# Performance work log

Hardware: AMD Instinct MI355X
Metric: run time of the kernel (lower is better)

The kernel has to match this reference:

```python
"""One inference step of a 4-layer hybrid streaming encoder trunk (chunk-causal, CHUNK = 64).

Every layer: adaLN(c)-modulated RMSNorm -> ONE combined input projection whose columns are split into
two parallel head groups: (A) multi-scale causal pooling mixer (4 channel groups, trailing windows
2/4/8/16) and (B) sliding-window grouped-query attention (window 128 rounded to 2 whole previous
chunks + own chunk, NoPE) with learned per-head attention sinks -> concat -> ONE output projection ->
adaLN-gated residual; then adaLN-modulated RMSNorm -> dense SwiGLU FFN -> gated residual.
Final RMSNorm.

Inputs:
  x_prompt   (BATCH, SEQ, D_MODEL)           first SEQ frames of new streams, positions 0..SEQ-1
  x_sample   (DEC_BATCH, DEC_SEQ, D_MODEL)   next frames of running streams, positions PAST_LEN..
  cache_pool (DEPTH, DEC_BATCH, POOL_HIST, POOL_WIDTH)            pooling-input rows PAST_LEN-15..PAST_LEN-1
  cache_k    (DEPTH, DEC_BATCH, WINDOW, N_KV_HEADS, HEAD_DIM)     K rows PAST_LEN-128..PAST_LEN-1
  cache_v    (DEPTH, DEC_BATCH, WINDOW, N_KV_HEADS, HEAD_DIM)     V rows PAST_LEN-128..PAST_LEN-1
  c_prompt (BATCH, D_MODEL), c_sample (DEC_BATCH, D_MODEL)  per-sequence conditioning vectors
  weights stacked on a leading DEPTH axis (shared by both request groups)
Returns the tuple
  (y_prompt    (BATCH, SEQ, D_MODEL),
   y_sample    (DEC_BATCH, DEC_SEQ, D_MODEL),
   pool_prompt (DEPTH, BATCH, POOL_HIST, POOL_WIDTH),
   k_prompt    (DEPTH, BATCH, WINDOW, N_KV_HEADS, HEAD_DIM),
   v_prompt    (DEPTH, BATCH, WINDOW, N_KV_HEADS, HEAD_DIM),
   pool_sample (DEPTH, DEC_BATCH, POOL_HIST, POOL_WIDTH),
   k_sample    (DEPTH, DEC_BATCH, WINDOW, N_KV_HEADS, HEAD_DIM),
   v_sample    (DEPTH, DEC_BATCH, WINDOW, N_KV_HEADS, HEAD_DIM))
where the *_prompt states are the rows the prompt leaves behind and the *_sample states are the
updated rolling buffers (newest rows after appending the DEC_SEQ new frames).
"""
import jax, jax.numpy as jnp
from jax import lax

D_MODEL = 1024
BATCH = 32
SEQ = 2048
DEPTH = 4
DEC_BATCH = 32
DEC_SEQ = 16
PAST_LEN = 4096

CHUNK = 64
MIX_WIDTH = D_MODEL
POOL_WIDTH = MIX_WIDTH // 2
POOL_WINDOWS = (2, 4, 8, 16)
N_POOL_GROUPS = len(POOL_WINDOWS)
POOL_GROUP = POOL_WIDTH // N_POOL_GROUPS
POOL_HIST = max(POOL_WINDOWS) - 1
HEAD_DIM = 64
ATTN_WIDTH = MIX_WIDTH - POOL_WIDTH
N_Q_HEADS = ATTN_WIDTH // HEAD_DIM
N_KV_HEADS = 2
GQA_GROUP = N_Q_HEADS // N_KV_HEADS
KV_WIDTH = N_KV_HEADS * HEAD_DIM
WINDOW = 128
WIN_CHUNKS = WINDOW // CHUNK
IN_WIDTH = POOL_WIDTH + ATTN_WIDTH + 2 * KV_WIDTH
D_FF = -(-8 * D_MODEL // (3 * 256)) * 256
EPS = 1e-6


def rmsnorm(x, g):
    xf = x.astype(jnp.float32)
    y = xf * lax.rsqrt(jnp.mean(xf * xf, axis=-1, keepdims=True) + EPS)
    return (y * g.astype(jnp.float32)).astype(x.dtype)


def multiscale_pool(u, hist, pos0, w_lin, scale):
    """u (B,T,P) pooling input at positions pos0..; hist (B,POOL_HIST,P) rows at pos0-15..pos0-1
    (zeros where the position is < 0). Trailing-window mean (cumulative-sum form, averaged over the
    frames that exist) minus the token, per-group linear map, per-channel scale."""
    B, T, P = u.shape
    z = jnp.concatenate([hist, u], axis=1).astype(jnp.float32)
    cs = jnp.concatenate([jnp.zeros((B, 1, P), jnp.float32), jnp.cumsum(z, axis=1)], axis=1)
    pos = pos0 + jnp.arange(T)
    means = []
    for g, w in enumerate(POOL_WINDOWS):
        sl = slice(g * POOL_GROUP, (g + 1) * POOL_GROUP)
        end = cs[:, POOL_HIST + 1:POOL_HIST + 1 + T, sl]
        start = cs[:, POOL_HIST + 1 - w:POOL_HIST + 1 - w + T, sl]
        cnt = jnp.minimum(pos + 1, w).astype(jnp.float32)[None, :, None]
        means.append((end - start) / cnt)
    d = (jnp.concatenate(means, axis=-1) - u.astype(jnp.float32)).astype(u.dtype)
    d = d.reshape(B, T, N_POOL_GROUPS, POOL_GROUP)
    y = jnp.einsum("btgc,gcd->btgd", d, w_lin).reshape(B, T, P)
    return y * scale


def sink_attention(q, k, v, mask, sinks):
    """q (..., Tq, KV, G, D), k/v (..., Tk, KV, D), mask broadcastable to (..., KV, G, Tq, Tk),
    sinks (KV, G): softmax over keys plus one learned sink logit per head (sink column dropped)."""
    s = jnp.einsum("...qhgd,...khd->...hgqk", q, k).astype(jnp.float32) * (HEAD_DIM ** -0.5)
    s = jnp.where(mask, s, -jnp.inf)
    sink = sinks.astype(jnp.float32)[:, :, None, None]
    m = jnp.maximum(jnp.max(s, axis=-1, keepdims=True), sink)
    p = jnp.exp(s - m)
    denom = jnp.sum(p, axis=-1, keepdims=True) + jnp.exp(sink - m)
    return jnp.einsum("...hgqk,...khd->...qhgd", (p / denom).astype(v.dtype), v)


def banded_window_attention(q, k, v, sinks):
    """Prompt path: query chunk c reads key chunks c-WIN_CHUNKS..c (banded blocks).
    q (B,T,N_Q_HEADS,D), k/v (B,T,KV,D) -> (B,T,ATTN_WIDTH)."""
    B, T = q.shape[:2]
    NC = T // CHUNK
    qb = q.reshape(B, NC, CHUNK, N_KV_HEADS, GQA_GROUP, HEAD_DIM)
    pad = ((0, 0), (WIN_CHUNKS * CHUNK, 0), (0, 0), (0, 0))
    kp = jnp.pad(k, pad).reshape(B, NC + WIN_CHUNKS, CHUNK, N_KV_HEADS, HEAD_DIM)
    vp = jnp.pad(v, pad).reshape(B, NC + WIN_CHUNKS, CHUNK, N_KV_HEADS, HEAD_DIM)
    kb = jnp.concatenate([kp[:, j:j + NC] for j in range(WIN_CHUNKS + 1)], axis=2)
    vb = jnp.concatenate([vp[:, j:j + NC] for j in range(WIN_CHUNKS + 1)], axis=2)
    kb_len = (WIN_CHUNKS + 1) * CHUNK
    key_chunk = jnp.arange(NC)[:, None] - WIN_CHUNKS + jnp.arange(kb_len)[None, :] // CHUNK
    mask = (key_chunk >= 0)[None, :, None, None, None, :]
    o = sink_attention(qb, kb, vb, mask, sinks)
    return o.reshape(B, T, ATTN_WIDTH)


def cached_window_attention(q, k_all, v_all, pos0, sinks):
    """Sample path: keys = WINDOW cached rows (positions pos0-WINDOW..pos0-1) + new rows."""
    B, T = q.shape[:2]
    qpos = pos0 + jnp.arange(T)
    kpos = pos0 - WINDOW + jnp.arange(WINDOW + T)
    qc = (qpos // CHUNK)[:, None]
    kc = (kpos // CHUNK)[None, :]
    mask = (kc <= qc) & (kc >= qc - WIN_CHUNKS) & (kpos[None, :] >= 0)
    qg = q.reshape(B, T, N_KV_HEADS, GQA_GROUP, HEAD_DIM)
    o = sink_attention(qg, k_all, v_all, mask, sinks)
    return o.reshape(B, T, ATTN_WIDTH)


def trunk_layer(x, c, hist_pool, hist_k, hist_v, pos0, w_ada, b_ada, g_mix, w_in, pool_w,
                pool_scale, sinks, w_out, g_ffn, w_gate_up, w_down):
    B, T, _ = x.shape
    mod = (jax.nn.silu(c) @ w_ada + b_ada)[:, None, :]
    sh1, sc1, ga1, sh2, sc2, ga2 = jnp.split(mod, 6, axis=-1)
    h = rmsnorm(x, g_mix) * (1 + sc1) + sh1
    proj = h @ w_in
    u, q, k, v = jnp.split(proj, [POOL_WIDTH, POOL_WIDTH + ATTN_WIDTH,
                                  POOL_WIDTH + ATTN_WIDTH + KV_WIDTH], axis=-1)
    q = q.reshape(B, T, N_Q_HEADS, HEAD_DIM)
    k = k.reshape(B, T, N_KV_HEADS, HEAD_DIM)
    v = v.reshape(B, T, N_KV_HEADS, HEAD_DIM)
    pool_out = multiscale_pool(u, hist_pool, pos0, pool_w, pool_scale)
    new_pool = jnp.concatenate([hist_pool, u], axis=1)[:, -POOL_HIST:]
    sk = sinks.reshape(N_KV_HEADS, GQA_GROUP)
    if hist_k is None:
        attn_out = banded_window_attention(q, k, v, sk)
        new_k, new_v = k[:, -WINDOW:], v[:, -WINDOW:]
    else:
        k_all = jnp.concatenate([hist_k, k], axis=1)
        v_all = jnp.concatenate([hist_v, v], axis=1)
        attn_out = cached_window_attention(q, k_all, v_all, pos0, sk)
        new_k, new_v = k_all[:, -WINDOW:], v_all[:, -WINDOW:]
    mix = jnp.concatenate([pool_out, attn_out], axis=-1) @ w_out
    x = x + ga1 * mix
    h = rmsnorm(x, g_ffn) * (1 + sc2) + sh2
    a, b = jnp.split(h @ w_gate_up, 2, axis=-1)
    x = x + ga2 * ((jax.nn.silu(a) * b) @ w_down)
    return x, new_pool, new_k, new_v


def setup_inputs(seed: int = 0) -> dict:
    key = jax.random.key(seed)
    ks = jax.random.split(key, 19)
    f32 = jnp.float32

    def nrm(k, shape, s):
        return jax.random.normal(k, shape, f32) * s

    return {
        "x_prompt": nrm(ks[0], (BATCH, SEQ, D_MODEL), 1.0),
        "x_sample": nrm(ks[1], (DEC_BATCH, DEC_SEQ, D_MODEL), 1.0),
        "cache_pool": nrm(ks[2], (DEPTH, DEC_BATCH, POOL_HIST, POOL_WIDTH), 1.0),
        "cache_k": nrm(ks[3], (DEPTH, DEC_BATCH, WINDOW, N_KV_HEADS, HEAD_DIM), 1.0),
        "cache_v": nrm(ks[4], (DEPTH, DEC_BATCH, WINDOW, N_KV_HEADS, HEAD_DIM), 1.0),
        "c_prompt": nrm(ks[5], (BATCH, D_MODEL), 1.0),
        "c_sample": nrm(ks[6], (DEC_BATCH, D_MODEL), 1.0),
        "w_ada": nrm(ks[7], (DEPTH, D_MODEL, 6 * D_MODEL), 0.5 * D_MODEL ** -0.5),
        "b_ada": nrm(ks[8], (DEPTH, 6 * D_MODEL), 0.02),
        "g_mix": 1.0 + nrm(ks[9], (DEPTH, D_MODEL), 0.02),
        "w_in": nrm(ks[10], (DEPTH, D_MODEL, IN_WIDTH), D_MODEL ** -0.5),
        "pool_w": nrm(ks[11], (DEPTH, N_POOL_GROUPS, POOL_GROUP, POOL_GROUP), POOL_GROUP ** -0.5),
        "pool_scale": 1.0 + nrm(ks[12], (DEPTH, POOL_WIDTH), 0.1),
        "sinks": nrm(ks[13], (DEPTH, N_Q_HEADS), 1.0),
        "w_out": nrm(ks[14], (DEPTH, MIX_WIDTH, D_MODEL), MIX_WIDTH ** -0.5),
        "g_ffn": 1.0 + nrm(ks[15], (DEPTH, D_MODEL), 0.02),
        "w_gate_up": nrm(ks[16], (DEPTH, D_MODEL, 2 * D_FF), D_MODEL ** -0.5),
        "w_down": nrm(ks[17], (DEPTH, D_FF, D_MODEL), D_FF ** -0.5),
        "g_final": 1.0 + nrm(ks[18], (D_MODEL,), 0.02),
    }


def reference(x_prompt, x_sample, cache_pool, cache_k, cache_v, c_prompt, c_sample, w_ada, b_ada,
              g_mix, w_in, pool_w, pool_scale, sinks, w_out, g_ffn, w_gate_up, w_down, g_final):
    xp, xs = x_prompt, x_sample
    zero_hist = jnp.zeros((xp.shape[0], POOL_HIST, POOL_WIDTH), xp.dtype)
    pool_p, k_p, v_p, pool_s, k_s, v_s = [], [], [], [], [], []
    for l in range(DEPTH):
        lw = (w_ada[l], b_ada[l], g_mix[l], w_in[l], pool_w[l], pool_scale[l], sinks[l],
              w_out[l], g_ffn[l], w_gate_up[l], w_down[l])
        xp, npool, nk, nv = trunk_layer(xp, c_prompt, zero_hist, None, None, 0, *lw)
        pool_p.append(npool); k_p.append(nk); v_p.append(nv)
        xs, npool, nk, nv = trunk_layer(xs, c_sample, cache_pool[l], cache_k[l], cache_v[l],
                                        PAST_LEN, *lw)
        pool_s.append(npool); k_s.append(nk); v_s.append(nv)
    y_prompt = rmsnorm(xp, g_final)
    y_sample = rmsnorm(xs, g_final)
    return (y_prompt, y_sample, jnp.stack(pool_p), jnp.stack(k_p), jnp.stack(v_p),
            jnp.stack(pool_s), jnp.stack(k_s), jnp.stack(v_s))
```

## Files before the change

### kernel.hip

```cpp
#include <hip/hip_runtime.h>
#include <hip/hip_cooperative_groups.h>
#include <cstdio>
#include <cstdint>
namespace cg = cooperative_groups;

constexpr int DM = 1024, NBP = 32, SEQ = 2048, DEPTH = 4, NBS = 32, DSEQ = 16;
constexpr int MP = NBP * SEQ, MS = NBS * DSEQ, MT = MP + MS;
constexpr int PW = 512, AW = 512, KVW = 128, INW = 1280, DFF = 2816, NGU = 2 * DFF, NSEQ = 64, WIN = 128, PH = 15;
constexpr float EPS = 1e-6f;
constexpr float QSCALE = 0.125f * 1.4426950408889634f;
constexpr float LOG2E = 1.4426950408889634f;
constexpr size_t O_YP = 0, O_YS = (size_t)MP * DM, O_POOLP = O_YS + (size_t)MS * DM, SZ_POOL = (size_t)DEPTH * 32 * PH * PW, SZ_KV = (size_t)DEPTH * 32 * WIN * KVW;
constexpr size_t O_KP = O_POOLP + SZ_POOL, O_VP = O_KP + SZ_KV, O_POOLS = O_VP + SZ_KV, O_KS = O_POOLS + SZ_POOL, O_VS = O_KS + SZ_KV, O_END = O_VS + SZ_KV;
constexpr size_t WS_WIN = 0, WS_WO = WS_WIN + (size_t)DEPTH * INW * DM * 2, WS_WGU = WS_WO + (size_t)DEPTH * DM * DM * 2, WS_WD = WS_WGU + (size_t)DEPTH * NGU * DM * 2;
constexpr size_t WS_MOD = WS_WD + (size_t)DEPTH * DM * DFF * 2, WS_BIN = WS_MOD + (size_t)DEPTH * NSEQ * 6 * DM * 4, WS_BGU = WS_BIN + (size_t)DEPTH * NSEQ * INW * 4;
constexpr size_t WS_RSS = WS_BGU + (size_t)DEPTH * NSEQ * NGU * 4, WS_XN = WS_RSS + (size_t)MT * 16 * 4, WS_U = WS_XN + (size_t)MT * DM * 2;
constexpr size_t WS_Q = WS_U + (size_t)MT * PW * 2, WS_K = WS_Q + (size_t)MT * AW * 2, WS_V = WS_K + (size_t)MT * KVW * 2, WS_MIX = WS_V + (size_t)MT * KVW * 2;
constexpr size_t WS_H = WS_U  , WS_END = WS_H + (size_t)MT * DFF * 2;
static_assert(WS_MIX + (size_t)MT * DM * 2 <= WS_END, "H overlay covers U..MIX");
constexpr size_t WS_CTL = (WS_END + 4095) / 4096 * 4096, CTL_BYTES = 16384;
constexpr size_t WS_TOTAL = WS_CTL + CTL_BYTES;
constexpr int LDS_BYTES = 147456, XB_LDS_OFF = 131072 + 1024, EPI_LDS_OFF = 131072 + 2048, EGU_LDS_OFF = EPI_LDS_OFF + 6144;

namespace pg8 {
// ... 470 lines not shown

__device__ __forceinline__ void phase0a(const Args& a, LAS unsigned char* lds, int tid, int lane, int wave, int cw = 16) {
    const int gw = blockIdx.x * 8 + wave, NGW = gridDim.x * 8, r = lane & 31, h = lane >> 5;
    LAS float* scr = (LAS float*)(lds + wave * 16384);
    float* mod = (float*)(a.ws + WS_MOD);
    bf16 *WinT = (bf16*)(a.ws + WS_WIN), *WoT = (bf16*)(a.ws + WS_WO), *WguT = (bf16*)(a.ws + WS_WGU), *WdT = (bf16*)(a.ws + WS_WD);
    constexpr int I_MOD = DEPTH * (6 * DM / 64), I_FOLD = DEPTH * 4 * 2 * (DM / 32);
    constexpr int T_IN = (DM / 64) * (INW / 64), T_OB = (512 / 64) * (DM / 64), T_GU = (DM / 64) * (NGU / 64), T_D = (DFF / 64) * (DM / 64), T_L = T_IN + T_OB + T_GU + T_D;
    constexpr int NITEMS = I_MOD + I_FOLD + DEPTH * T_L;
    for (int q = blockIdx.x; q < I_MOD; q += gridDim.x) {
        const int l = q / (6 * DM / 64), n0 = (q % (6 * DM / 64)) * 64;
        wg_sgemm64x2(lds, DM, LA_silu{a.c_prompt, a.c_sample}, LB_plain{a.w_ada + (size_t)l * DM * 6 * DM + n0, 6 * DM}, mod + (size_t)l * NSEQ * 6 * DM + n0, 6 * DM, a.b_ada + l * 6 * DM + n0, lane, wave);
    }
    LAS unsigned* ctr = (LAS unsigned*)(lds + XB_LDS_OFF) + cw;
    for (int it = grab(ctr, lane); it < NITEMS - I_MOD; it = grab(ctr, lane)) {
        int q = it; int ln = lane; asm volatile("" : "+v"(ln));
        if (q < I_FOLD) {
            const int nb = q % (DM / 32), half = (q / (DM / 32)) & 1, g = (q / (2 * DM / 32)) & 3, l = q / (8 * DM / 32), n0 = nb * 32;
            f32x16 c0, c1; sgemm64_1(0, 128, LA_rows{a.pool_w + ((size_t)(l * 4 + g) * 128 + half * 64) * 128, 128}, LB_scaled{a.w_out + ((size_t)l * DM + g * 128) * DM + n0, DM, a.pool_scale + l * PW + g * 128}, c0, c1, lane);
            bf16* wo = WoT + ((size_t)l * DM + n0 + r) * DM + g * 128 + half * 64 + 4 * h;
#pragma unroll
            for (int ig = 0; ig < 4; ++ig) { u32x2 w0, w1; w0.x = cvtpk(c0[4 * ig], c0[4 * ig + 1]); w0.y = cvtpk(c0[4 * ig + 2], c0[4 * ig + 3]); w1.x = cvtpk(c1[4 * ig], c1[4 * ig + 1]); w1.y = cvtpk(c1[4 * ig + 2], c1[4 * ig + 3]);
                *(u32x2*)(wo + 8 * ig) = w0; *(u32x2*)(wo + 32 + 8 * ig) = w1; }
            continue; }
        q -= I_FOLD;
        const int l = q / T_L; q -= l * T_L;
        if (q < T_IN) { const int kb = q / (INW / 64), nb = q % (INW / 64); transpose_item(a.w_in + ((size_t)l * DM + 64 * kb) * INW + 64 * nb, INW, WinT + (size_t)l * INW * DM, DM, 64 * nb, 64 * kb, scr, ln); continue; }
        q -= T_IN;
        if (q < T_OB) { const int kb = q / (DM / 64), nb = q % (DM / 64); transpose_item(a.w_out + ((size_t)l * DM + 512 + 64 * kb) * DM + 64 * nb, DM, WoT + (size_t)l * DM * DM, DM, 64 * nb, 512 + 64 * kb, scr, ln); continue; }
        q -= T_OB;
        if (q < T_GU) { const int kb = q / (NGU / 64), nb = q % (NGU / 64), o = 64 * nb, bj = o / DFF, rem = o - bj * DFF, orow = (rem >> 7) * 256 + bj * 128 + (rem & 127);
            transpose_item(a.w_gate_up + ((size_t)l * DM + 64 * kb) * NGU + o, NGU, WguT + (size_t)l * NGU * DM, DM, orow, 64 * kb, scr, ln); continue; }
        q -= T_GU;
        { const int kb = q / (DM / 64), nb = q % (DM / 64); transpose_item(a.w_down + ((size_t)l * DFF + 64 * kb) * DM + 64 * nb, DM, WdT + (size_t)l * DM * DFF, DFF, 64 * nb, 64 * kb, scr, ln); }
    }
    constexpr int CP4 = (WIN - DSEQ) * KVW / 4, NCP = DEPTH * 32 * 2 * CP4;
    for (int i = blockIdx.x * 512 + tid; i < NCP; i += gridDim.x * 512) {
        const int e = i % CP4, lb2 = i / CP4, kv = lb2 & 1, lb = lb2 >> 1;
        const f32x4 v = *(const f32x4*)((kv ? a.cache_v : a.cache_k) + ((size_t)lb * WIN + DSEQ) * KVW + 4 * e);
        *(f32x4*)(a.out + (kv ? O_VS : O_KS) + (size_t)lb * WIN * KVW + 4 * e) = v;
    }
}

__device__ __forceinline__ void phase0b(const Args& a, LAS unsigned char* lds, int tid, int lane, int wave, int cw = 17) {
    const int gw = blockIdx.x * 8 + wave, NGW = gridDim.x * 8, r = lane & 31, h = lane >> 5;
    const float* mod = (const float*)(a.ws + WS_MOD);
    float *bin = (float*)(a.ws + WS_BIN), *bgu = (float*)(a.ws + WS_BGU);
    constexpr int I_BIN = DEPTH * (INW / 32), I_BGU = DEPTH * (NGU / 32);
    bf16* XN = (bf16*)(a.ws + WS_XN); float* rss = (float*)(a.ws + WS_RSS);
    LAS unsigned* ctr = (LAS unsigned*)(lds + XB_LDS_OFF) + cw;
    constexpr int RCH = 8, I_ROWS = MT / RCH;
    for (int it = grab(ctr, lane); it < I_BIN + I_BGU + I_ROWS; it = grab(ctr, lane)) {
        if (it < I_BIN + I_BGU) {
            const bool gu = it >= I_BIN; const int q = gu ? it - I_BIN : it, NW = gu ? NGU : INW, l = q / (NW / 32), n0 = (q % (NW / 32)) * 32;
            const bf16* wp = (const bf16*)(a.ws + (gu ? WS_WGU : WS_WIN)) + ((size_t)l * NW + n0 + r) * DM + 8 * h;
            const float* sp = mod + ((size_t)l * NSEQ + r) * 6 * DM + (gu ? 3 * DM : 0) + 8 * h;
            f32x16 c0, c1;
#pragma unroll
            for (int i = 0; i < 16; ++i) { c0[i] = 0.f; c1[i] = 0.f; }
#pragma unroll 4
            for (int kk = 0; kk < DM; kk += 16) {
                const bf16x8 w = *(const bf16x8*)(wp + kk);
#pragma unroll
                for (int blk = 0; blk < 2; ++blk) { const float* s = sp + (size_t)blk * 32 * 6 * DM + kk; const f32x4 s0 = *(const f32x4*)s, s1 = *(const f32x4*)(s + 4);
                    const u32x4 hi = pack8(s0, s1); f32x4 h0, h1; pg8::unpack8(hi, h0, h1); const u32x4 lo = pack8(s0 - h0, s1 - h1);
                    if (blk == 0) { c0 = MFMA_BF(w, __builtin_bit_cast(bf16x8, hi), c0); c0 = MFMA_BF(w, __builtin_bit_cast(bf16x8, lo), c0); }
                    else { c1 = MFMA_BF(w, __builtin_bit_cast(bf16x8, hi), c1); c1 = MFMA_BF(w, __builtin_bit_cast(bf16x8, lo), c1); } }
            }
            float* ob = (gu ? bgu : bin) + ((size_t)l * NSEQ + r) * NW + n0 + 4 * h;
#pragma unroll
            for (int ig = 0; ig < 4; ++ig) { *(f32x4*)(ob + 8 * ig) = (f32x4){c0[4 * ig], c0[4 * ig + 1], c0[4 * ig + 2], c0[4 * ig + 3]}; *(f32x4*)(ob + (size_t)32 * NW + 8 * ig) = (f32x4){c1[4 * ig], c1[4 * ig + 1], c1[4 * ig + 2], c1[4 * ig + 3]}; }
            continue;
        }
        {
            const int row0 = (it - I_BIN - I_BGU) * RCH;
            f32x4 gm[4];
#pragma unroll
            for (int j = 0; j < 4; ++j) gm[j] = *(const f32x4*)(a.g_mix + 4 * (lane + 64 * j));
#pragma unroll
            for (int rb = 0; rb < RCH; rb += 4) {
                f32x4 v[4][4];
#pragma unroll
                for (int rr = 0; rr < 4; ++rr) { const int row = row0 + rb + rr; const float* xr = row < MP ? a.x_prompt + (size_t)row * DM : a.x_sample + (size_t)(row - MP) * DM;
#pragma unroll
                    for (int j = 0; j < 4; ++j) v[rr][j] = *(const f32x4*)(xr + 4 * (lane + 64 * j)); }
#pragma unroll
                for (int rr = 0; rr < 4; ++rr) { const int row = row0 + rb + rr; const float* sc = mod + (size_t)pg8::row_seq(row) * 6 * DM + DM; float s = 0.f;
#pragma unroll
                    for (int j = 0; j < 4; ++j) s += (v[rr][j][0] * v[rr][j][0] + v[rr][j][1] * v[rr][j][1]) + (v[rr][j][2] * v[rr][j][2] + v[rr][j][3] * v[rr][j][3]);
                    s = wave_sum(s);
#pragma unroll
                    for (int j = 0; j < 4; ++j) { const int c = 4 * (lane + 64 * j); const f32x4 o = v[rr][j] * pg8::gm4(gm[j], *(const f32x4*)(sc + c));
                        u32x2 w; w.x = cvtpk(o[0], o[1]); w.y = cvtpk(o[2], o[3]); *(u32x2*)(XN + (size_t)row * DM + c) = w;
                    }
                    if (lane < 16) rss[(size_t)row * 16 + lane] = lane == 0 ? s : 0.f; }
            }
        }
    }
}

__device__ __forceinline__ void ld8(float (&o)[8], const bf16* p) { const u32x4 w = *(const u32x4*)p; o[0] = bf_lo(w.x); o[1] = bf_hi(w.x); o[2] = bf_lo(w.y); o[3] = bf_hi(w.y); o[4] = bf_lo(w.z); o[5] = bf_hi(w.z); o[6] = bf_lo(w.w); o[7] = bf_hi(w.w); }
__device__ __forceinline__ void pool_get(float (&o)[8], bool samp, int b, int t, int ch0, const bf16* U, const float* cpool) {
    if (t < 0) {
        if (samp) { const float* p = cpool + ((size_t)b * PH + (PH + t)) * PW + ch0; const f32x4 x = *(const f32x4*)p, y = *(const f32x4*)(p + 4); o[0] = x[0]; o[1] = x[1]; o[2] = x[2]; o[3] = x[3]; o[4] = y[0]; o[5] = y[1]; o[6] = y[2]; o[7] = y[3]; }
        else {
#pragma unroll
            for (int i = 0; i < 8; ++i) o[i] = 0.f; }
    } else ld8(o, U + ((size_t)(samp ? MP + b * DSEQ + t : b * SEQ + t)) * PW + ch0);
}
__device__ __forceinline__ void pool_phase(const Args& a, int l, int lane, int wave) {
    const int gw = blockIdx.x * 8 + wave, NGW = gridDim.x * 8;
    const bf16* U = (const bf16*)(a.ws + WS_U); bf16* MIX = (bf16*)(a.ws + WS_MIX);
    const float* cpool = a.cache_pool + (size_t)l * 32 * PH * PW;
    constexpr int NPB = MP / 16;
    for (int it = gw; it < 2 * (NPB + NBS); it += NGW) {
        const int hf = it & 1, blk = it >> 1; const bool samp = blk >= NPB;
        const int b = samp ? blk - NPB : blk >> 7, t0 = samp ? 0 : (blk & 127) * 16;
        const int ch = hf * 256 + lane * 4, wl = 1 + 2 * hf + (lane >> 5), w = 1 << wl;
        const size_t rowbase = samp ? (size_t)MP + b * DSEQ : (size_t)b * SEQ + t0;
        f32x4 S[31]; u32x2 raw[31];
#pragma unroll
        for (int i = 0; i < 31; ++i) {
            raw[i] = (u32x2){0u, 0u};
            if (samp && i < 15) S[i] = *(const f32x4*)(cpool + ((size_t)b * PH + i) * PW + ch);
            else if (samp || t0 - 15 + i >= 0) raw[i] = *(const u32x2*)(U + (rowbase + i - 15) * PW + ch);
        }
#pragma unroll
        for (int i = 0; i < 31; ++i) if (!(samp && i < 15)) S[i] = (f32x4){bf_lo(raw[i].x), bf_hi(raw[i].x), bf_lo(raw[i].y), bf_hi(raw[i].y)};
        f32x4 cur[16];
#pragma unroll
        for (int j = 0; j < 16; ++j) cur[j] = S[15 + j];
#pragma unroll
        for (int i = 30; i >= 1; --i) S[i] += S[i - 1];
        if (wl >= 2) {
#pragma unroll
            for (int i = 30; i >= 2; --i) S[i] += S[i - 2]; }
        if (wl >= 3) {
#pragma unroll
            for (int i = 30; i >= 4; --i) S[i] += S[i - 4]; }
        if (wl >= 4) {
#pragma unroll
            for (int i = 30; i >= 8; --i) S[i] += S[i - 8]; }
#pragma unroll
        for (int j = 0; j < 16; ++j) {
            const int t = t0 + j; const float inv = 1.0f / (float)((samp || t + 1 >= w) ? w : t + 1);
            const f32x4 d = S[15 + j] * inv - cur[j];
            u32x2 o; o.x = cvtpk(d[0], d[1]); o.y = cvtpk(d[2], d[3]);
            *(u32x2*)(MIX + (rowbase + j) * DM + ch) = o;
        }
    }
}

constexpr int KS_STRIDE = 144, VT_STRIDE = 408  , LDS_KS = 0, LDS_VT = 192 * KS_STRIDE;
__device__ __forceinline__ void attn_unit(const Args& a, LAS unsigned char* lds, int l, int unit, int tid, int lane, int wave) {
    const bf16 *Qb = (const bf16*)(a.ws + WS_Q), *Kb = (const bf16*)(a.ws + WS_K), *Vb = (const bf16*)(a.ws + WS_V); bf16* MIX = (bf16*)(a.ws + WS_MIX);
    const bool samp = unit < 2 * NBS;
    int b, c = 0, hkv;
    if (samp) { b = unit >> 1; hkv = unit & 1; } else { const int u2 = unit - 2 * NBS; hkv = u2 & 1; c = (u2 >> 1) & 31; b = u2 >> 6; }
    const int lo = samp ? 0 : (c >= 2 ? 0 : (2 - c) * 64), hi = samp ? WIN + DSEQ : 192;
    const u32x4 z4 = {0u, 0u, 0u, 0u};
    const int g = wave >> 1, th = wave & 1, r32 = lane & 31, h = lane >> 5;
    const int tok = 32 * th + r32; const bool rv = !samp || tok < DSEQ;
    const size_t qrow = samp ? (size_t)MP + b * DSEQ + (rv ? tok : 0) : (size_t)b * SEQ + c * 64 + tok;
    const int head = hkv * 4 + g;
    bf16x8 qr[4];
#pragma unroll
    for (int d0 = 0; d0 < 4; ++d0) { u32x4 q4 = z4; if (rv) q4 = *(const u32x4*)(Qb + qrow * AW + head * 64 + d0 * 16 + h * 8); qr[d0] = __builtin_bit_cast(bf16x8, q4); }
    __syncthreads();
    for (int p = tid; p < 192 * 8; p += 512) { const int slot = p >> 3, ch = p & 7; u32x4 val = z4;
        if (slot >= lo && slot < hi) {
            if (samp && slot < WIN) { const float* s = a.cache_k + ((((size_t)l * 32 + b) * WIN + slot) * 2 + hkv) * 64 + ch * 8; val = pack8(*(const f32x4*)s, *(const f32x4*)(s + 4)); }
            else { const size_t grow = samp ? (size_t)MP + b * DSEQ + (slot - WIN) : (size_t)b * SEQ + (c - 2) * 64 + slot; val = *(const u32x4*)(Kb + grow * KVW + hkv * 64 + ch * 8); } }
        *(LAS u32x4*)(lds + LDS_KS + slot * KS_STRIDE + ch * 16) = val; }
    for (int p = tid; p < 96 * 8; p += 512) { const int jp = p >> 3, ch = p & 7, slot = 2 * jp; u32x4 va = z4, vb = z4;
        if (slot >= lo && slot < hi) {
            if (samp && slot < WIN) { const float* s = a.cache_v + ((((size_t)l * 32 + b) * WIN + slot) * 2 + hkv) * 64 + ch * 8; va = pack8(*(const f32x4*)s, *(const f32x4*)(s + 4)); vb = pack8(*(const f32x4*)(s + 128), *(const f32x4*)(s + 132)); }
            else { const size_t grow = samp ? (size_t)MP + b * DSEQ + (slot - WIN) : (size_t)b * SEQ + (c - 2) * 64 + slot; const bf16* s = Vb + grow * KVW + hkv * 64 + ch * 8; va = *(const u32x4*)s; vb = *(const u32x4*)(s + KVW); } }
        LAS unsigned* vt = (LAS unsigned*)(lds + LDS_VT + (ch * 8) * VT_STRIDE + jp * 4);
#pragma unroll
        for (int i = 0; i < 4; ++i) { const unsigned wa = va[i], wb = vb[i];
            vt[(2 * i) * (VT_STRIDE / 4)] = (wa & 0xffffu) | (wb << 16); vt[(2 * i + 1) * (VT_STRIDE / 4)] = (wa >> 16) | (wb & 0xffff0000u); } }
    __syncthreads();
    if (samp && th == 1) return;
    f32x16 s[6];
#pragma unroll
    for (int blk = 0; blk < 6; ++blk) {
#pragma unroll
        for (int i = 0; i < 16; ++i) s[blk][i] = 0.f;
#pragma unroll
        for (int d0 = 0; d0 < 4; ++d0) { const bf16x8 kf = *(const LAS bf16x8*)(lds + LDS_KS + (32 * blk + r32) * KS_STRIDE + d0 * 32 + h * 16); s[blk] = MFMA_BF(kf, qr[d0], s[blk]); }
        __builtin_amdgcn_sched_barrier(0);
    }
    const float sink2 = a.sinks[l * 8 + head] * LOG2E;
    if (lo > 0 || hi < 192) {
#pragma unroll
        for (int blk = 0; blk < 6; ++blk)
#pragma unroll
            for (int i = 0; i < 16; ++i) { const int slot = 32 * blk + crow(i, h); if (slot < lo || slot >= hi) s[blk][i] = -INFINITY; }
    }
    float mx = sink2;
#pragma unroll
    for (int blk = 0; blk < 6; ++blk)
#pragma unroll
        for (int i = 0; i < 16; ++i) mx = fmaxf(mx, s[blk][i]);
    mx = fmaxf(mx, __shfl_xor(mx, 32));
    float sum = 0.f; f32x4 sum4 = {0.f, 0.f, 0.f, 0.f}; u32x4 pk[12];
#pragma unroll
    for (int blk = 0; blk < 6; ++blk) {
        s[blk] = s[blk] - mx;
#pragma unroll
        for (int i = 0; i < 16; ++i) s[blk][i] = __builtin_amdgcn_exp2f(s[blk][i]);
        sum4 += ((f32x4){s[blk][0], s[blk][1], s[blk][2], s[blk][3]} + (f32x4){s[blk][4], s[blk][5], s[blk][6], s[blk][7]}) + ((f32x4){s[blk][8], s[blk][9], s[blk][10], s[blk][11]} + (f32x4){s[blk][12], s[blk][13], s[blk][14], s[blk][15]});
#pragma unroll
        for (int s2 = 0; s2 < 2; ++s2) { pk[2 * blk + s2].x = cvtpk(s[blk][8 * s2], s[blk][8 * s2 + 1]); pk[2 * blk + s2].y = cvtpk(s[blk][8 * s2 + 2], s[blk][8 * s2 + 3]); pk[2 * blk + s2].z = cvtpk(s[blk][8 * s2 + 4], s[blk][8 * s2 + 5]); pk[2 * blk + s2].w = cvtpk(s[blk][8 * s2 + 6], s[blk][8 * s2 + 7]); }
        __builtin_amdgcn_sched_barrier(0);
    }
    sum = (sum4[0] + sum4[1]) + (sum4[2] + sum4[3]);
    sum += __shfl_xor(sum, 32);
    const float inv = 1.0f / (sum + __builtin_amdgcn_exp2f(sink2 - mx));
    if (rv || true) {
        bf16* op = MIX + qrow * DM + 512 + head * 64 + 4 * h;
#pragma unroll
        for (int db = 0; db < 2; ++db) {
            f32x16 o;
#pragma unroll
            for (int i = 0; i < 16; ++i) o[i] = 0.f;
#pragma unroll
            for (int blk = 0; blk < 6; ++blk)
#pragma unroll
                for (int s2 = 0; s2 < 2; ++s2) {
                    const bf16x8 pf = __builtin_bit_cast(bf16x8, pk[2 * blk + s2]);
                    const LAS unsigned char* vp = lds + LDS_VT + (32 * db + r32) * VT_STRIDE + (32 * blk + 16 * s2 + 4 * h) * 2;
                    const s16x4 vlo = *(const LAS s16x4*)vp, vhi = *(const LAS s16x4*)(vp + 16);
                    const bf16x8 vf = {vlo[0], vlo[1], vlo[2], vlo[3], vhi[0], vhi[1], vhi[2], vhi[3]};
                    o = MFMA_BF(vf, pf, o);
                    __builtin_amdgcn_sched_barrier(0);
                }
            if (rv) {
#pragma unroll
                for (int ig = 0; ig < 4; ++ig) { u32x2 w; w.x = cvtpk(o[4 * ig] * inv, o[4 * ig + 1] * inv); w.y = cvtpk(o[4 * ig + 2] * inv, o[4 * ig + 3] * inv); *(u32x2*)(op + 32 * db + 8 * ig) = w; } }
        }
    }
}

__device__ __forceinline__ void state_phase(const Args& a, int l, int tid) {
    const bf16 *U = (const bf16*)(a.ws + WS_U), *Kb = (const bf16*)(a.ws + WS_K), *Vb = (const bf16*)(a.ws + WS_V);
    constexpr int N_PP = 32 * PH * (PW / 8), N_KP = 32 * WIN * (KVW / 8), N_PS = 32 * PH * (PW / 8), N_KS = 32 * DSEQ * (KVW / 8), NTOT = N_PP + 2 * N_KP + N_PS + 2 * N_KS;
    for (int i = blockIdx.x * 512 + tid; i < NTOT; i += gridDim.x * 512) {
        int q = i; const bf16* src; float* dst;
        if (q < N_PP) { const int c8 = q % (PW / 8), t = (q / (PW / 8)) % PH, b = q / (PW / 8 * PH);
            src = U + ((size_t)b * SEQ + (SEQ - PH) + t) * PW + 8 * c8; dst = a.out + O_POOLP + (((size_t)l * 32 + b) * PH + t) * PW + 8 * c8; }
        else if ((q -= N_PP) < 2 * N_KP) { const int kv = q >= N_KP; if (kv) q -= N_KP; const int c8 = q % (KVW / 8), t = (q / (KVW / 8)) % WIN, b = q / (KVW / 8 * WIN);
            src = (kv ? Vb : Kb) + ((size_t)b * SEQ + (SEQ - WIN) + t) * KVW + 8 * c8; dst = a.out + (kv ? O_VP : O_KP) + (((size_t)l * 32 + b) * WIN + t) * KVW + 8 * c8; }
        else if ((q -= 2 * N_KP) < N_PS) { const int c8 = q % (PW / 8), t = (q / (PW / 8)) % PH, b = q / (PW / 8 * PH);
            src = U + ((size_t)MP + b * DSEQ + 1 + t) * PW + 8 * c8; dst = a.out + O_POOLS + (((size_t)l * 32 + b) * PH + t) * PW + 8 * c8; }
        else { q -= N_PS; const int kv = q >= N_KS; if (kv) q -= N_KS; const int c8 = q % (KVW / 8), t = (q / (KVW / 8)) % DSEQ, b = q / (KVW / 8 * DSEQ);
            src = (kv ? Vb : Kb) + ((size_t)MP + b * DSEQ + t) * KVW + 8 * c8; dst = a.out + (kv ? O_VS : O_KS) + (((size_t)l * 32 + b) * WIN + (WIN - DSEQ) + t) * KVW + 8 * c8; }
        float v[8]; ld8(v, src);
        *(f32x4*)dst = (f32x4){v[0], v[1], v[2], v[3]}; *(f32x4*)(dst + 4) = (f32x4){v[4], v[5], v[6], v[7]};
    }
}


template <int KS, class F>
__device__ __forceinline__ void side_gemm(LAS unsigned char* lds, const bf16* A, const bf16* Bt, int K, int ncp, const F& f, int tid, int wave) {
    constexpr int NSUB = 8 / KS;
    const int lane = tid & 63, r = lane & 31, h = lane >> 5, kc = wave & (KS - 1), sub = wave / KS, nitems = (MS / 32) * ncp, Kc = K / KS;
    LAS float* red = (LAS float*)lds + sub * ((KS > 1 ? KS - 1 : 1) * 32 * 64);
    for (int it0 = blockIdx.x * NSUB; it0 < nitems; it0 += gridDim.x * NSUB) {
        const int it = it0 + sub; const bool act = it < nitems; const int rb = it & 15, cp = it >> 4;
        f32x16 c0, c1;
#pragma unroll
        for (int i = 0; i < 16; ++i) { c0[i] = 0.f; c1[i] = 0.f; }
        if (act) {
            const bf16* ap = A + (size_t)(rb * 32 + r) * K + kc * Kc + 8 * h;
            const bf16* b0 = Bt + (size_t)((cp >> 2) * 256 + (cp & 3) * 32 + r) * K + kc * Kc + 8 * h; const bf16* b1 = b0 + (size_t)128 * K;
#pragma unroll (KS == 1 ? 16 : 8)
            for (int k = 0; k < Kc; k += 16) { const bf16x8 af = *(const bf16x8*)(ap + k), w0 = *(const bf16x8*)(b0 + k), w1 = *(const bf16x8*)(b1 + k); c0 = MFMA_BF(w0, af, c0); c1 = MFMA_BF(w1, af, c1); }
            if (KS > 1 && kc != 0) {
#pragma unroll
                for (int i = 0; i < 16; ++i) { red[((kc - 1) * 32 + i) * 64 + lane] = c0[i]; red[((kc - 1) * 32 + 16 + i) * 64 + lane] = c1[i]; } }
        }
        if (KS > 1) __syncthreads();
        if (act && kc == 0) {
            if (KS > 1) {
#pragma unroll (KS > 4 ? 1 : 3)
                for (int p = 0; p < KS - 1; ++p)
#pragma unroll
                    for (int i = 0; i < 16; ++i) { c0[i] += red[(p * 32 + i) * 64 + lane]; c1[i] += red[(p * 32 + 16 + i) * 64 + lane]; } }
            f(MP + rb * 32 + r, h, cp, c0, c1);
        }
        if (KS > 1) __syncthreads();
    }
    if (KS == 1) __syncthreads();
}
#define V4(c, ig) ((f32x4){c[4 * (ig)], c[4 * (ig) + 1], c[4 * (ig) + 2], c[4 * (ig) + 3]})
__device__ __forceinline__ u32x2 pack4(f32x4 v) { u32x2 w; w.x = cvtpk(v[0], v[1]); w.y = cvtpk(v[2], v[3]); return w; }
__device__ __forceinline__ float row_rstd(const float* rss, int row) { const f32x4* p = (const f32x4*)(rss + (size_t)row * 16); const f32x4 a = p[0], b = p[1], c = p[2], d = p[3];
    return rsqrtf((((a[0] + a[1]) + (a[2] + a[3])) + ((b[0] + b[1]) + (b[2] + b[3])) + ((c[0] + c[1]) + (c[2] + c[3])) + ((d[0] + d[1]) + (d[2] + d[3]))) * (1.0f / DM) + EPS); }
struct SIn { const float* rss; const float* bias; bf16 *U, *Q, *K, *V;
    __device__ __forceinline__ void operator()(int row, int h, int cp, const f32x16& c0, const f32x16& c1) const {
        const int pn = cp >> 2, cb = pn * 256 + (cp & 3) * 32 + 4 * h; bf16 *d0, *d1; int pitch; float sc = 1.f;
        if (pn < 2) { d0 = U + cb; d1 = d0 + 128; pitch = PW; } else if (pn < 4) { d0 = Q + (cb - 512); d1 = d0 + 128; pitch = AW; sc = QSCALE; } else { d0 = K + (cb - 1024); d1 = V + (cb - 1024); pitch = KVW; }
        const float rs = row_rstd(rss, row) * sc; const float* bp = bias + (size_t)pg8::row_seq(row) * INW + cb;
#pragma unroll
        for (int ig = 0; ig < 4; ++ig) { *(u32x2*)(d0 + (size_t)row * pitch + 8 * ig) = pack4(V4(c0, ig) * rs + *(const f32x4*)(bp + 8 * ig) * sc); *(u32x2*)(d1 + (size_t)row * pitch + 8 * ig) = pack4(V4(c1, ig) * rs + *(const f32x4*)(bp + 128 + 8 * ig) * sc); }
    } };
struct SRes { bf16* xn; const float* gate; const float* psc; const float* pg; const float* nsc; const float* ng; float* rss;
    __device__ __forceinline__ void operator()(int row, int h, int cp, const f32x16& c0, const f32x16& c1) const {
        const int cb = (cp >> 2) * 256 + (cp & 3) * 32 + 4 * h; const size_t so = (size_t)pg8::row_seq(row) * (6 * DM); float ss = 0.f;
#pragma unroll
        for (int hb = 0; hb < 2; ++hb)
#pragma unroll
            for (int ig = 0; ig < 4; ++ig) { const int c = cb + hb * 128 + 8 * ig; const u32x2 w = *(const u32x2*)(xn + (size_t)row * DM + c);
                const f32x4 x = (f32x4){bf_lo(w.x), bf_hi(w.x), bf_lo(w.y), bf_hi(w.y)} * (1.0f / pg8::gm4(*(const f32x4*)(pg + c), *(const f32x4*)(psc + so + c))) + *(const f32x4*)(gate + so + c) * (hb ? V4(c1, ig) : V4(c0, ig));
                ss += (x[0] * x[0] + x[1] * x[1]) + (x[2] * x[2] + x[3] * x[3]);
                *(u32x2*)(xn + (size_t)row * DM + c) = pack4(nsc ? x * pg8::gm4(*(const f32x4*)(ng + c), *(const f32x4*)(nsc + so + c)) : x); }
        ss += __shfl_xor(ss, 32); if (h == 0) rss[(size_t)row * 16 + cp] = ss;
    } };
struct SGU { const float* rss; const float* bias; bf16* H;
    __device__ __forceinline__ void operator()(int row, int h, int cp, const f32x16& c0, const f32x16& c1) const {
        const int pn = cp >> 2, wc = cp & 3; const float rs = row_rstd(rss, row); const float* bp = bias + (size_t)pg8::row_seq(row) * NGU + pn * 256 + wc * 32 + 4 * h;
#pragma unroll
        for (int ig = 0; ig < 4; ++ig) { const f32x4 a = V4(c0, ig) * rs + *(const f32x4*)(bp + 8 * ig), b = V4(c1, ig) * rs + *(const f32x4*)(bp + 128 + 8 * ig); f32x4 o;
#pragma unroll
            for (int i = 0; i < 4; ++i) o[i] = a[i] * b[i] * __builtin_amdgcn_rcpf(1.0f + __builtin_amdgcn_exp2f(-LOG2E * a[i]));
            *(u32x2*)(H + (size_t)row * DFF + pn * 128 + wc * 32 + 4 * h + 8 * ig) = pack4(o); }
    } };

#define CAS __attribute__((address_space(4)))
__device__ __forceinline__ Args load_args(const CAS Args* p) {
#if defined(__HIP_DEVICE_COMPILE__)
    asm volatile("" : "+s"(p)); Args r; const CAS unsigned long long* q = (const CAS unsigned long long*)p; const float** d = (const float**)&r;
#pragma unroll
    for (int i = 0; i < (int)(sizeof(Args) / 8); ++i) d[i] = (const float*)(const __attribute__((address_space(1))) float*)q[i];
    return r;
#else
    return Args{};
#endif
}
__device__ __forceinline__ int mk_tid(int wave) { unsigned z; asm volatile("s_mov_b32 %0, 0" : "=s"(z)); return wave * 64 + (int)__builtin_amdgcn_mbcnt_hi(~0u, __builtin_amdgcn_mbcnt_lo(~0u, z)); }
__global__ void __launch_bounds__(512, 2) fwd_megakernel(Args a_kernarg) {
    extern __shared__ __attribute__((aligned(16))) unsigned char lds_raw[];
    LAS unsigned char* lds = (LAS unsigned char*)lds_raw;
    cg::grid_group grid = cg::this_grid();
    const CAS Args* ap = (const CAS Args*)__builtin_amdgcn_kernarg_segment_ptr();
    const int wave = __builtin_amdgcn_readfirstlane(threadIdx.x >> 6), G = gridDim.x, bx = blockIdx.x;
    if (threadIdx.x < 64) ((LAS unsigned*)(lds + XB_LDS_OFF))[threadIdx.x] = 0u;
    __syncthreads();
    { const Args a = load_args(ap); (void)xcd_barrier_post((unsigned*)(a.ws + WS_CTL), (volatile LAS unsigned*)(lds + XB_LDS_OFF)); }
#define GRID_BAR() do { const Args a_ = load_args(ap); XcdBarrier b_; b_.bar = (unsigned*)(a_.ws + WS_CTL); b_.x = xb_xcc_id(); b_.st = (volatile LAS unsigned*)(lds + XB_LDS_OFF); xcd_barrier(b_); } while (0)
#ifndef SKIP_P0
#if defined(PROBE_P0X2) || defined(PROBE_P0AX2)
    { const Args a = load_args(ap); const int tid = mk_tid(wave); phase0a(a, lds, tid, tid & 63, wave, 18); }
    GRID_BAR();
#endif
#ifdef PROBE_P0X2
    { const Args a = load_args(ap); const int tid = mk_tid(wave); phase0b(a, lds, tid, tid & 63, wave, 19); }
    GRID_BAR();
#endif
    { const Args a = load_args(ap); const int tid = mk_tid(wave); phase0a(a, lds, tid, tid & 63, wave); }
    grid.sync();
    { const Args a = load_args(ap); const int tid = mk_tid(wave); phase0b(a, lds, tid, tid & 63, wave); }
    GRID_BAR();
#endif
#pragma nounroll
    for (int l = 0; l < DEPTH; ++l) {
#ifndef SKIP_P1
        {
            const Args a = load_args(ap);
            { const int tid = mk_tid(wave); SIn F{(const float*)(a.ws + WS_RSS), (const float*)(a.ws + WS_BIN) + (size_t)l * NSEQ * INW, (bf16*)(a.ws + WS_U), (bf16*)(a.ws + WS_Q), (bf16*)(a.ws + WS_K), (bf16*)(a.ws + WS_V)};
              side_gemm<4>(lds, (const bf16*)(a.ws + WS_XN) + (size_t)MP * DM, (const bf16*)(a.ws + WS_WIN) + (size_t)l * INW * DM, DM, INW / 64, F, tid, wave); }
            pg8::Gemm g{(const bf16*)(a.ws + WS_XN), (const bf16*)(a.ws + WS_WIN) + (size_t)l * INW * DM, MP, INW, DM}; pg8::StaticOrder S; S.init(MP, INW, G, bx);
            pg8::EpiIn E{(const float*)(a.ws + WS_RSS), (const float*)(a.ws + WS_BIN) + (size_t)l * NSEQ * INW, (bf16*)(a.ws + WS_U), (bf16*)(a.ws + WS_Q), (bf16*)(a.ws + WS_K), (bf16*)(a.ws + WS_V)};
            pg8::gemm_phase<pg8::EpiIn, pg8::StaticOrder, true, true>(lds, g, S, E, mk_tid(wave));
#ifdef PROBE_P1X2
            asm volatile("" ::: "memory"); pg8::gemm_phase<pg8::EpiIn, pg8::StaticOrder, true, true>(lds, g, S, E, mk_tid(wave));
#endif
        }
#endif
        GRID_BAR();
#ifndef SKIP_P2
        {
            const Args a = load_args(ap); const int tid = mk_tid(wave), lane = tid & 63;
#ifdef PROBE_P2X2
            for (int rep = 0; rep < 2; ++rep) { asm volatile("" ::: "memory");
#endif
            state_phase(a, l, tid);
            pool_phase(a, l, lane, wave);
            for (int unit = bx; unit < 2 * NBS + NBP * 32 * 2; unit += G) attn_unit(a, lds, l, unit, tid, lane, wave);
            __syncthreads();
#ifdef PROBE_P2X2
            }
#endif
        }
#endif
        GRID_BAR();
#ifndef SKIP_P3
        {
            const Args a = load_args(ap);
            bf16* X = (bf16*)(a.ws + WS_XN); const float* modl = (const float*)(a.ws + WS_MOD) + (size_t)l * NSEQ * 6 * DM;
            { const int tid = mk_tid(wave); SRes F{X, modl + 2 * DM, modl + DM, a.g_mix + l * DM, modl + 4 * DM, a.g_ffn + l * DM, (float*)(a.ws + WS_RSS)};
              side_gemm<8>(lds, (const bf16*)(a.ws + WS_MIX) + (size_t)MP * DM, (const bf16*)(a.ws + WS_WO) + (size_t)l * DM * DM, DM, DM / 64, F, tid, wave); }
            pg8::Gemm g{(const bf16*)(a.ws + WS_MIX), (const bf16*)(a.ws + WS_WO) + (size_t)l * DM * DM, MP, DM, DM}; pg8::StaticOrder S; S.init(MP, DM, G, bx, 1);
            pg8::EpiRes E{X, modl + 2 * DM, modl + DM, a.g_mix + l * DM, modl + 4 * DM, a.g_ffn + l * DM, (float*)(a.ws + WS_RSS), (LAS float*)(lds + EPI_LDS_OFF)};
            pg8::gemm_phase<pg8::EpiRes, pg8::StaticOrder, true, true>(lds, g, S, E, mk_tid(wave));
        }
#endif
        GRID_BAR();
#ifndef SKIP_P4
        {
            const Args a = load_args(ap);
            { const int tid = mk_tid(wave); SGU F{(const float*)(a.ws + WS_RSS), (const float*)(a.ws + WS_BGU) + (size_t)l * NSEQ * NGU, (bf16*)(a.ws + WS_H)};
              side_gemm<1>(lds, (const bf16*)(a.ws + WS_XN) + (size_t)MP * DM, (const bf16*)(a.ws + WS_WGU) + (size_t)l * NGU * DM, DM, NGU / 64, F, tid, wave); }
            pg8::Gemm g{(const bf16*)(a.ws + WS_XN), (const bf16*)(a.ws + WS_WGU) + (size_t)l * NGU * DM, MP, NGU, DM}; pg8::StaticOrder S; S.init(MP, NGU, G, bx);
            pg8::EpiGU E{(const float*)(a.ws + WS_RSS), (const float*)(a.ws + WS_BGU) + (size_t)l * NSEQ * NGU, (bf16*)(a.ws + WS_H), (LAS float*)(lds + EGU_LDS_OFF)};
            pg8::gemm_phase<pg8::EpiGU, pg8::StaticOrder, true, true>(lds, g, S, E, mk_tid(wave));
#ifdef PROBE_P4X2
            asm volatile("" ::: "memory"); pg8::gemm_phase<pg8::EpiGU, pg8::StaticOrder, true, true>(lds, g, S, E, mk_tid(wave));
#endif
        }
#endif
        GRID_BAR();
#ifndef SKIP_P5
        {
            const Args a = load_args(ap);
            bf16* X = (bf16*)(a.ws + WS_XN); const float* modl = (const float*)(a.ws + WS_MOD) + (size_t)l * NSEQ * 6 * DM;
            const bool last = l == DEPTH - 1;
            { const int tid = mk_tid(wave); SRes F{X, modl + 5 * DM, modl + 4 * DM, a.g_ffn + l * DM, last ? nullptr : modl + NSEQ * 6 * DM + DM, a.g_mix + (last ? 0 : (l + 1) * DM), (float*)(a.ws + WS_RSS)};
              side_gemm<8>(lds, (const bf16*)(a.ws + WS_H) + (size_t)MP * DFF, (const bf16*)(a.ws + WS_WD) + (size_t)l * DM * DFF, DFF, DM / 64, F, tid, wave); }
            pg8::Gemm g{(const bf16*)(a.ws + WS_H), (const bf16*)(a.ws + WS_WD) + (size_t)l * DM * DFF, MP, DM, DFF}; pg8::StaticOrder S; S.init(MP, DM, G, bx, 1);
            pg8::EpiRes E{X, modl + 5 * DM, modl + 4 * DM, a.g_ffn + l * DM, last ? nullptr : modl + NSEQ * 6 * DM + DM, a.g_mix + (last ? 0 : (l + 1) * DM), (float*)(a.ws + WS_RSS), (LAS float*)(lds + EPI_LDS_OFF)};
            pg8::gemm_phase<pg8::EpiRes, pg8::StaticOrder, true, true>(lds, g, S, E, mk_tid(wave));
        }
#endif
        GRID_BAR();
    }
    {
        const Args a = load_args(ap); const int lane = mk_tid(wave) & 63;
        const bf16* X = (const bf16*)(a.ws + WS_XN); const float* rss = (const float*)(a.ws + WS_RSS);
        f32x4 g0[2], g1[2];
#pragma unroll
        for (int j = 0; j < 2; ++j) { g0[j] = *(const f32x4*)(a.g_final + 8 * (lane + 64 * j)); g1[j] = *(const f32x4*)(a.g_final + 8 * (lane + 64 * j) + 4); }
#pragma unroll 2
        for (int row = bx * 8 + wave; row < MT; row += G * 8) {
            const float pr = lane < 16 ? rss[(size_t)row * 16 + lane] : 0.f;
            const u32x4 w0 = *(const u32x4*)(X + (size_t)row * DM + 8 * lane), w1 = *(const u32x4*)(X + (size_t)row * DM + 8 * (lane + 64));
            const float rstd = rsqrtf(wave_sum(pr) * (1.0f / DM) + EPS);
            float* yr = a.out + (size_t)row * DM; f32x4 lo, hi;
            pg8::unpack8(w0, lo, hi); *(f32x4*)(yr + 8 * lane) = lo * rstd * g0[0]; *(f32x4*)(yr + 8 * lane + 4) = hi * rstd * g1[0];
            pg8::unpack8(w1, lo, hi); *(f32x4*)(yr + 8 * (lane + 64)) = lo * rstd * g0[1]; *(f32x4*)(yr + 8 * (lane + 64) + 4) = hi * rstd * g1[1];
        }
    }
}

extern "C" void kernel_launch(void* const* d_in, const int* in_sizes, int n_in, void* d_out, int out_size, void* d_ws, size_t ws_size, hipStream_t stream) {
    static int grid = 0;
    if (grid == 0) {
        if (n_in != 19 || (size_t)out_size != O_END || ws_size < WS_TOTAL) { fprintf(stderr, "kernel_launch: shape mismatch (n_in %d out %d ws %zu need %zu)\n", n_in, out_size, ws_size, (size_t)WS_TOTAL); grid = -1; return; }
        int dev = 0, cus = 0, per_cu = 0;
        hipGetDevice(&dev); hipDeviceGetAttribute(&cus, hipDeviceAttributeMultiprocessorCount, dev);
        if (hipFuncSetAttribute((const void*)fwd_megakernel, hipFuncAttributeMaxDynamicSharedMemorySize, LDS_BYTES) != hipSuccess) { fprintf(stderr, "kernel_launch: hipFuncSetAttribute failed\n"); grid = -1; return; }
        if (hipOccupancyMaxActiveBlocksPerMultiprocessor(&per_cu, (const void*)fwd_megakernel, 512, LDS_BYTES) != hipSuccess || per_cu < 1) { fprintf(stderr, "kernel_launch: occupancy query says %d\n", per_cu); per_cu = 1; }
        (void)hipGetLastError();
        grid = cus;
    }
    if (grid < 0) return;
    if (hipMemsetAsync((char*)d_ws + WS_CTL, 0, CTL_BYTES, stream) != hipSuccess) { fprintf(stderr, "kernel_launch: memset failed\n"); return; }
    Args a{};
    const float** f = (const float**)&a;
    for (int i = 0; i < 19; ++i) f[i] = (const float*)d_in[i];
    a.out = (float*)d_out; a.ws = (unsigned char*)d_ws;
    void* args[] = {&a};
    hipError_t e = hipLaunchCooperativeKernel((const void*)fwd_megakernel, dim3(grid), dim3(512), args, LDS_BYTES, stream);
    if (e != hipSuccess) fprintf(stderr, "kernel_launch: cooperative launch failed: %s (grid %d)\n", hipGetErrorString(e), grid);
}
```

Baseline: 6.772 ms.

## Double-buffer attention K/V staging and prefetch next unit during compute

Restructures the attention phase into a software-pipelined loop. Each iteration issues global loads of K/V and Q for the next work unit into registers before computing the current unit, then writes them into an alternate LDS buffer afterwards. The aim is to hide global-memory latency behind the QK/PV MFMA work and to need one barrier per unit instead of two. In exchange it raises register pressure from the prefetch registers, which may lower occupancy or cause spills.

```diff
diff --git a/kernel.hip b/kernel.hip
--- a/kernel.hip
+++ b/kernel.hip
@@ -646,36 +646,70 @@
 }
 
 constexpr int KS_STRIDE = 144, VT_STRIDE = 408  , LDS_KS = 0, LDS_VT = 192 * KS_STRIDE;
-__device__ __forceinline__ void attn_unit(const Args& a, LAS unsigned char* lds, int l, int unit, int tid, int lane, int wave) {
-    const bf16 *Qb = (const bf16*)(a.ws + WS_Q), *Kb = (const bf16*)(a.ws + WS_K), *Vb = (const bf16*)(a.ws + WS_V); bf16* MIX = (bf16*)(a.ws + WS_MIX);
-    const bool samp = unit < 2 * NBS;
-    int b, c = 0, hkv;
+__device__ __forceinline__ int mk_tid(int wave);
+struct AttnPre { u32x4 k[3], va[2], vb[2]; };
+__device__ __forceinline__ void attn_decode(int unit, bool& samp, int& b, int& c, int& hkv, int& lo, int& hi) {
+    samp = unit < 2 * NBS; c = 0;
     if (samp) { b = unit >> 1; hkv = unit & 1; } else { const int u2 = unit - 2 * NBS; hkv = u2 & 1; c = (u2 >> 1) & 31; b = u2 >> 6; }
-    const int lo = samp ? 0 : (c >= 2 ? 0 : (2 - c) * 64), hi = samp ? WIN + DSEQ : 192;
+    lo = samp ? 0 : (c >= 2 ? 0 : (2 - c) * 64); hi = samp ? WIN + DSEQ : 192;
+}
+__device__ __forceinline__ void attn_fetch(const Args& a, int l, int unit, int tid, AttnPre& P) {
+    const bf16 *Kb = (const bf16*)(a.ws + WS_K), *Vb = (const bf16*)(a.ws + WS_V);
+    bool samp; int b, c, hkv, lo, hi; attn_decode(unit, samp, b, c, hkv, lo, hi);
     const u32x4 z4 = {0u, 0u, 0u, 0u};
-    const int g = wave >> 1, th = wave & 1, r32 = lane & 31, h = lane >> 5;
+#pragma unroll
+    for (int i = 0; i < 3; ++i) { const int p = tid + 512 * i, slot = p >> 3, ch = p & 7; u32x4 val = z4;
+        if (slot >= lo && slot < hi) {
+            if (samp && slot < WIN) { const float* s = a.cache_k + ((((size_t)l * 32 + b) * WIN + slot) * 2 + hkv) * 64 + ch * 8; val = pack8(*(const f32x4*)s, *(const f32x4*)(s + 4)); }
+            else { const size_t grow = samp ? (size_t)MP + b * DSEQ + (slot - WIN) : (size_t)b * SEQ + (c - 2) * 64 + slot; val = *(const u32x4*)(Kb + grow * KVW + hkv * 64 + ch * 8); } }
+        P.k[i] = val; }
+#pragma unroll
+    for (int i = 0; i < 2; ++i) { const int p = tid + 512 * i, jp = p >> 3, ch = p & 7, slot = 2 * jp; u32x4 va = z4, vb = z4;
+        if (p < 96 * 8 && slot >= lo && slot < hi) {
+            if (samp && slot < WIN) { const float* s = a.cache_v + ((((size_t)l * 32 + b) * WIN + slot) * 2 + hkv) * 64 + ch * 8; va = pack8(*(const f32x4*)s, *(const f32x4*)(s + 4)); vb = pack8(*(const f32x4*)(s + 128), *(const f32x4*)(s + 132)); }
+            else { const size_t grow = samp ? (size_t)MP + b * DSEQ + (slot - WIN) : (size_t)b * SEQ + (c - 2) * 64 + slot; const bf16* s = Vb + grow * KVW + hkv * 64 + ch * 8; va = *(const u32x4*)s; vb = *(const u32x4*)(s + KVW); } }
+        P.va[i] = va; P.vb[i] = vb; }
+}
+__device__ __forceinline__ void attn_stage(LAS unsigned char* lds, int tid, const AttnPre& P) {
+#pragma unroll
+    for (int i = 0; i < 3; ++i) { const int p = tid + 512 * i, slot = p >> 3, ch = p & 7; *(LAS u32x4*)(lds + LDS_KS + slot * KS_STRIDE + ch * 16) = P.k[i]; }
+#pragma unroll
+    for (int i = 0; i < 2; ++i) { const int p = tid + 512 * i, jp = p >> 3, ch = p & 7;
+        if (p < 96 * 8) { LAS unsigned* vt = (LAS unsigned*)(lds + LDS_VT + (ch * 8) * VT_STRIDE + jp * 4);
+#pragma unroll
+            for (int j = 0; j < 4; ++j) { const unsigned wa = P.va[i][j], wb = P.vb[i][j];
+                vt[(2 * j) * (VT_STRIDE / 4)] = (wa & 0xffffu) | (wb << 16); vt[(2 * j + 1) * (VT_STRIDE / 4)] = (wa >> 16) | (wb & 0xffff0000u); } } }
+}
+__device__ __forceinline__ void attn_qload(const Args& a, int unit, int lane, int wave, bf16x8 (&q)[4]) {
+    const bf16* Qb = (const bf16*)(a.ws + WS_Q);
+    bool samp; int b, c, hkv, lo, hi; attn_decode(unit, samp, b, c, hkv, lo, hi);
+    const int g = wave >> 1, th = wave & 1, r32 = lane & 31, h = lane >> 5, tok = 32 * th + r32; const bool rv = !samp || tok < DSEQ;
+    const size_t qrow = samp ? (size_t)MP + b * DSEQ + (rv ? tok : 0) : (size_t)b * SEQ + c * 64 + tok;
+    const u32x4 z4 = {0u, 0u, 0u, 0u};
+#pragma unroll
+    for (int d0 = 0; d0 < 4; ++d0) { u32x4 q4 = z4; if (rv) q4 = *(const u32x4*)(Qb + qrow * AW + (hkv * 4 + g) * 64 + d0 * 16 + h * 8); q[d0] = __builtin_bit_cast(bf16x8, q4); }
+}
+__device__ __forceinline__ void attn_phase(const Args& a, LAS unsigned char* lds0, int l, int bx, int G, int wave) {
+    constexpr int NU = 2 * NBS + NBP * 32 * 2, BUFB = 55296;
+    const bf16* Qb = (const bf16*)(a.ws + WS_Q); bf16* MIX = (bf16*)(a.ws + WS_MIX);
+    bf16x8 qr[4];
+    if (bx < NU) { const int t = mk_tid(wave); AttnPre P; attn_fetch(a, l, bx, t, P); attn_qload(a, bx, t & 63, wave, qr); attn_stage(lds0, t, P); }
+    __syncthreads();
+    int buf = 0;
+    for (int unit = bx; unit < NU; unit += G, buf ^= 1) {
+        int tid = mk_tid(wave); asm volatile("" : "+v"(tid)); const int lane = tid & 63;
+        LAS unsigned char* lds = lds0 + buf * BUFB;
+        bool samp; int b, c, hkv, lo, hi; attn_decode(unit, samp, b, c, hkv, lo, hi);
+        const u32x4 z4 = {0u, 0u, 0u, 0u};
+        const int g = wave >> 1, th = wave & 1, r32 = lane & 31, h = lane >> 5;
     const int tok = 32 * th + r32; const bool rv = !samp || tok < DSEQ;
     const size_t qrow = samp ? (size_t)MP + b * DSEQ + (rv ? tok : 0) : (size_t)b * SEQ + c * 64 + tok;
     const int head = hkv * 4 + g;
-    bf16x8 qr[4];
-#pragma unroll
-    for (int d0 = 0; d0 < 4; ++d0) { u32x4 q4 = z4; if (rv) q4 = *(const u32x4*)(Qb + qrow * AW + head * 64 + d0 * 16 + h * 8); qr[d0] = __builtin_bit_cast(bf16x8, q4); }
-    __syncthreads();
-    for (int p = tid; p < 192 * 8; p += 512) { const int slot = p >> 3, ch = p & 7; u32x4 val = z4;
-        if (slot >= lo && slot < hi) {
-            if (samp && slot < WIN) { const float* s = a.cache_k + ((((size_t)l * 32 + b) * WIN + slot) * 2 + hkv) * 64 + ch * 8; val = pack8(*(const f32x4*)s, *(const f32x4*)(s + 4)); }
-            else { const size_t grow = samp ? (size_t)MP + b * DSEQ + (slot - WIN) : (size_t)b * SEQ + (c - 2) * 64 + slot; val = *(const u32x4*)(Kb + grow * KVW + hkv * 64 + ch * 8); } }
-        *(LAS u32x4*)(lds + LDS_KS + slot * KS_STRIDE + ch * 16) = val; }
-    for (int p = tid; p < 96 * 8; p += 512) { const int jp = p >> 3, ch = p & 7, slot = 2 * jp; u32x4 va = z4, vb = z4;
-        if (slot >= lo && slot < hi) {
-            if (samp && slot < WIN) { const float* s = a.cache_v + ((((size_t)l * 32 + b) * WIN + slot) * 2 + hkv) * 64 + ch * 8; va = pack8(*(const f32x4*)s, *(const f32x4*)(s + 4)); vb = pack8(*(const f32x4*)(s + 128), *(const f32x4*)(s + 132)); }
-            else { const size_t grow = samp ? (size_t)MP + b * DSEQ + (slot - WIN) : (size_t)b * SEQ + (c - 2) * 64 + slot; const bf16* s = Vb + grow * KVW + hkv * 64 + ch * 8; va = *(const u32x4*)s; vb = *(const u32x4*)(s + KVW); } }
-        LAS unsigned* vt = (LAS unsigned*)(lds + LDS_VT + (ch * 8) * VT_STRIDE + jp * 4);
-#pragma unroll
-        for (int i = 0; i < 4; ++i) { const unsigned wa = va[i], wb = vb[i];
-            vt[(2 * i) * (VT_STRIDE / 4)] = (wa & 0xffffu) | (wb << 16); vt[(2 * i + 1) * (VT_STRIDE / 4)] = (wa >> 16) | (wb & 0xffff0000u); } }
-    __syncthreads();
-    if (samp && th == 1) return;
+        const bool active = !(samp && th == 1);
+        AttnPre P; const bool more = unit + G < NU;
+        if (active) {
+        bf16x8 qn[4];
+        if (more) { attn_fetch(a, l, unit + G, tid, P); attn_qload(a, unit + G, lane, wave, qn); }
     f32x16 s[6];
 #pragma unroll
     for (int blk = 0; blk < 6; ++blk) {
@@ -734,6 +768,13 @@
 #pragma unroll
                 for (int ig = 0; ig < 4; ++ig) { u32x2 w; w.x = cvtpk(o[4 * ig] * inv, o[4 * ig + 1] * inv); w.y = cvtpk(o[4 * ig + 2] * inv, o[4 * ig + 3] * inv); *(u32x2*)(op + 32 * db + 8 * ig) = w; } }
         }
+    }
+        if (more) {
+#pragma unroll
+            for (int d0 = 0; d0 < 4; ++d0) qr[d0] = qn[d0]; }
+        } else if (more) { attn_fetch(a, l, unit + G, tid, P); attn_qload(a, unit + G, lane, wave, qr); }
+        if (more) attn_stage(lds0 + (buf ^ 1) * BUFB, tid, P);
+        __syncthreads();
     }
 }
 
@@ -882,8 +923,7 @@
 #endif
             state_phase(a, l, tid);
             pool_phase(a, l, lane, wave);
-            for (int unit = bx; unit < 2 * NBS + NBP * 32 * 2; unit += G) attn_unit(a, lds, l, unit, tid, lane, wave);
-            __syncthreads();
+            attn_phase(a, lds, l, bx, G, wave);
 #ifdef PROBE_P2X2
             }
 #endif
```

New measurement: 6.736 ms, median of 2. No clear change (-0.5%).
